# Kernel tuning notes

Hardware: AMD Instinct MI355X
Metric: run time of the kernel (lower is better)

Reference implementation:

```python
"""Hybrid bidirectional encoder trunk (Hymba-style parallel head groups).

Each layer: RMSNorm -> one combined input projection whose columns are split among
  A) chunked gMLP spatial gating (6 heads x 128 ch, 128-position chunks, full 128x128 W_s),
  B) FNet Fourier mixing (4 groups x 128 ch, Re of orthonormal 2-D DFT over (positions, group channels)),
  C) bidirectional S5 diagonal SSM (48 groups x 16 ch, 64 complex states per group, ZOH,
     associative scan each direction, Re(C h) + D u, then GELU + sigmoid GLU),
per-mixer output RMSNorm, concat -> one output projection -> residual; then RMSNorm -> SwiGLU FFN -> residual.
Final RMSNorm. Two request batches share all weights.
Inputs: x_prompt (BATCH, SEQ, D_MODEL), x_sample (DEC_BATCH, DEC_SEQ, D_MODEL).
Outputs: (y_prompt (BATCH, SEQ, D_MODEL), y_sample (DEC_BATCH, DEC_SEQ, D_MODEL)).
"""
import math
import jax, jax.numpy as jnp
from jax import lax

D_MODEL = 2048
BATCH = 4
SEQ = 4096
DEPTH = 2
DEC_BATCH = 2
DEC_SEQ = 4096

MIX_WIDTH = D_MODEL
A_HEADS = 6
A_HEAD_DIM = 128
A_WIDTH = A_HEADS * A_HEAD_DIM
CHUNK = 128
B_HEADS = 4
B_HEAD_DIM = 128
B_WIDTH = B_HEADS * B_HEAD_DIM
C_WIDTH = MIX_WIDTH - A_WIDTH - B_WIDTH
C_GROUP = 16
C_GROUPS = C_WIDTH // C_GROUP
C_STATE = 64
IN_WIDTH = 2 * A_WIDTH + B_WIDTH + C_WIDTH
D_FF = -(-8 * D_MODEL // (3 * 256)) * 256
EPS = 1e-6


def rms_norm(x, g):
    xf = x.astype(jnp.float32)
    y = xf * lax.rsqrt(jnp.mean(xf * xf, axis=-1, keepdims=True) + EPS)
    return (y * g.astype(jnp.float32)).astype(x.dtype)


def gmlp_mixer(z, v_gain, w_s, b_s):
    nb, s, _ = z.shape
    z = jax.nn.gelu(z)
    u, v = jnp.split(z, 2, axis=-1)
    v = rms_norm(v.reshape(nb, s, A_HEADS, A_HEAD_DIM), v_gain.reshape(A_HEADS, A_HEAD_DIM))
    vc = v.reshape(nb, s // CHUNK, CHUNK, A_HEADS, A_HEAD_DIM)
    mixed = jnp.einsum('hqk,bnkhd->bnqhd', w_s, vc) + b_s.T[None, None, :, :, None]
    return u * mixed.reshape(nb, s, A_WIDTH)


def fourier_mixer(z):
    nb, s, _ = z.shape
    zh = z.reshape(nb, s, B_HEADS, B_HEAD_DIM).astype(jnp.float32)
    f = jnp.fft.fft2(zh, axes=(1, 3), norm='ortho').real
    return f.reshape(nb, s, B_WIDTH).astype(z.dtype)


def _complex_diag_scan(a_re, a_im, x_re, x_im, reverse):
    def combine(e1, e2):
        a1r, a1i, x1r, x1i = e1
        a2r, a2i, x2r, x2i = e2
        return (a2r * a1r - a2i * a1i,
                a2r * a1i + a2i * a1r,
                a2r * x1r - a2i * x1i + x2r,
                a2r * x1i + a2i * x1r + x2i)
    ar = jnp.broadcast_to(a_re, x_re.shape)
    ai = jnp.broadcast_to(a_im, x_re.shape)
    _, _, hr, hi = lax.associative_scan(combine, (ar, ai, x_re, x_im), axis=1, reverse=reverse)
    return hr, hi


def s5_mixer(z, lam_re, lam_im, log_step, b_re, b_im, c_re, c_im, d_skip, w_glu, b_glu):
    nb, s, _ = z.shape
    f32 = jnp.float32
    u = z.reshape(nb, s, C_GROUPS, C_GROUP).astype(f32)
    lr = lam_re.astype(f32)
    li = lam_im.astype(f32)
    step = jnp.exp(log_step.astype(f32))[..., None]
    mag = jnp.exp(lr * step)
    ab_re = mag * jnp.cos(li * step)
    ab_im = mag * jnp.sin(li * step)
    den = lr * lr + li * li
    nr = ab_re - 1.0
    q_re = (nr * lr + ab_im * li) / den
    q_im = (ab_im * lr - nr * li) / den
    br = b_re.astype(f32)[None]
    bi = b_im.astype(f32)[None]
    bb_re = q_re[..., None] * br - q_im[..., None] * bi
    bb_im = q_re[..., None] * bi + q_im[..., None] * br
    h_re = 0.0
    h_im = 0.0
    for t, rev in ((0, False), (1, True)):
        xr = jnp.einsum('bsgc,gpc->bsgp', u, bb_re[t])
        xi = jnp.einsum('bsgc,gpc->bsgp', u, bb_im[t])
        hr, hi = _complex_diag_scan(ab_re[t], ab_im[t], xr, xi, rev)
        h_re = h_re + hr
        h_im = h_im + hi
    y = (jnp.einsum('bsgp,gcp->bsgc', h_re, c_re.astype(f32))
         - jnp.einsum('bsgp,gcp->bsgc', h_im, c_im.astype(f32))
         + d_skip.astype(f32).reshape(C_GROUPS, C_GROUP) * u)
    y = jax.nn.gelu(y.reshape(nb, s, C_WIDTH)).astype(z.dtype)
    return y * jax.nn.sigmoid(y @ w_glu + b_glu)


def trunk(x, p):
    for l in range(DEPTH):
        h = rms_norm(x, p['norm1_g'][l])
        zin = h @ p['w_in'][l]
        za = zin[..., :2 * A_WIDTH]
        zb = zin[..., 2 * A_WIDTH:2 * A_WIDTH + B_WIDTH]
        zc = zin[..., 2 * A_WIDTH + B_WIDTH:]
        ya = gmlp_mixer(za, p['a_v_g'][l], p['a_ws'][l], p['a_bs'][l])
        yb = fourier_mixer(zb)
        yc = s5_mixer(zc, p['c_lam_re'][l], p['c_lam_im'][l], p['c_log_step'][l],
                      p['c_b_re'][l], p['c_b_im'][l], p['c_c_re'][l], p['c_c_im'][l],
                      p['c_d'][l], p['c_w_glu'][l], p['c_b_glu'][l])
        og = p['out_norm_g'][l]
        y = jnp.concatenate([
            rms_norm(ya, og[:A_WIDTH]),
            rms_norm(yb, og[A_WIDTH:A_WIDTH + B_WIDTH]),
            rms_norm(yc, og[A_WIDTH + B_WIDTH:])], axis=-1)
        x = x + y @ p['w_out'][l]
        h = rms_norm(x, p['norm2_g'][l])
        x = x + (jax.nn.silu(h @ p['w_gate'][l]) * (h @ p['w_up'][l])) @ p['w_down'][l]
    return rms_norm(x, p['final_g'])


def setup_inputs(seed: int = 0) -> dict:
    key = jax.random.key(seed)
    k = jax.random.split(key, 24)
    f32 = jnp.float32
    nrm = lambda kk, shape, scale: jax.random.normal(kk, shape, f32) * scale
    n_idx = jnp.arange(C_STATE, dtype=f32)
    return {
        'x_prompt': nrm(k[0], (BATCH, SEQ, D_MODEL), 1.0),
        'x_sample': nrm(k[1], (DEC_BATCH, DEC_SEQ, D_MODEL), 1.0),
        'norm1_g': 1.0 + nrm(k[2], (DEPTH, D_MODEL), 0.02),
        'w_in': nrm(k[3], (DEPTH, D_MODEL, IN_WIDTH), D_MODEL ** -0.5),
        'a_v_g': 1.0 + nrm(k[4], (DEPTH, A_WIDTH), 0.02),
        'a_ws': nrm(k[5], (DEPTH, A_HEADS, CHUNK, CHUNK), 0.5 * CHUNK ** -0.5),
        'a_bs': 1.0 + nrm(k[6], (DEPTH, A_HEADS, CHUNK), 0.02),
        'c_lam_re': -0.5 + nrm(k[7], (DEPTH, 2, C_GROUPS, C_STATE), 0.01),
        'c_lam_im': math.pi * n_idx + nrm(k[8], (DEPTH, 2, C_GROUPS, C_STATE), 0.01),
        'c_log_step': jax.random.uniform(k[9], (DEPTH, 2, C_GROUPS), f32, math.log(1e-3), math.log(1e-1)),
        'c_b_re': nrm(k[10], (DEPTH, C_GROUPS, C_STATE, C_GROUP), (2 * C_GROUP) ** -0.5),
        'c_b_im': nrm(k[11], (DEPTH, C_GROUPS, C_STATE, C_GROUP), (2 * C_GROUP) ** -0.5),
        'c_c_re': nrm(k[12], (DEPTH, C_GROUPS, C_GROUP, C_STATE), C_STATE ** -0.5),
        'c_c_im': nrm(k[13], (DEPTH, C_GROUPS, C_GROUP, C_STATE), C_STATE ** -0.5),
        'c_d': nrm(k[14], (DEPTH, C_WIDTH), 1.0),
        'c_w_glu': nrm(k[15], (DEPTH, C_WIDTH, C_WIDTH), C_WIDTH ** -0.5),
        'c_b_glu': nrm(k[16], (DEPTH, C_WIDTH), 0.02),
        'out_norm_g': 1.0 + nrm(k[17], (DEPTH, MIX_WIDTH), 0.02),
        'w_out': nrm(k[18], (DEPTH, MIX_WIDTH, D_MODEL), MIX_WIDTH ** -0.5),
        'norm2_g': 1.0 + nrm(k[19], (DEPTH, D_MODEL), 0.02),
        'w_gate': nrm(k[20], (DEPTH, D_MODEL, D_FF), D_MODEL ** -0.5),
        'w_up': nrm(k[21], (DEPTH, D_MODEL, D_FF), D_MODEL ** -0.5),
        'w_down': nrm(k[22], (DEPTH, D_FF, D_MODEL), D_FF ** -0.5),
        'final_g': 1.0 + nrm(k[23], (D_MODEL,), 0.02),
    }


def reference(x_prompt, x_sample, norm1_g, w_in, a_v_g, a_ws, a_bs, c_lam_re, c_lam_im,
              c_log_step, c_b_re, c_b_im, c_c_re, c_c_im, c_d, c_w_glu, c_b_glu,
              out_norm_g, w_out, norm2_g, w_gate, w_up, w_down, final_g):
    p = dict(norm1_g=norm1_g, w_in=w_in, a_v_g=a_v_g, a_ws=a_ws, a_bs=a_bs,
             c_lam_re=c_lam_re, c_lam_im=c_lam_im, c_log_step=c_log_step,
             c_b_re=c_b_re, c_b_im=c_b_im, c_c_re=c_c_re, c_c_im=c_c_im, c_d=c_d,
             c_w_glu=c_w_glu, c_b_glu=c_b_glu, out_norm_g=out_norm_g, w_out=w_out,
             norm2_g=norm2_g, w_gate=w_gate, w_up=w_up, w_down=w_down, final_g=final_g)
    y_prompt = trunk(x_prompt, p)
    y_sample = trunk(x_sample, p)
    return (y_prompt, y_sample)
```

## Files before the change

kernel.hip:

```cpp
#include <hip/hip_runtime.h>
#include <hip/hip_cooperative_groups.h>
#include <cstdio>
#include <cstdint>
namespace cg = cooperative_groups;

#ifndef MK_ONE_LAUNCH
#define MK_ONE_LAUNCH 1
#endif

#define LAS __attribute__((address_space(3)))
typedef unsigned short bf16_t;
typedef short bf16x8 __attribute__((ext_vector_type(8)));
typedef float f32x4 __attribute__((ext_vector_type(4)));
typedef float f32x2 __attribute__((ext_vector_type(2)));
typedef unsigned u32x4 __attribute__((ext_vector_type(4)));
typedef unsigned u32x2 __attribute__((ext_vector_type(2)));

constexpr int T = 24576, DM = 2048, NBATCH = 6, SEQ = 4096, DFF = 5632, INW = 2816;
constexpr int NGRP = 48, NCHUNK = T / 32;
constexpr float EPS = 1e-6f;
constexpr int NTHREADS = 512;
constexpr int LDS_BYTES = 131072 + 1024;

constexpr size_t WS_WINAC = 0;
constexpr size_t WS_WINBF = WS_WINAC + (size_t)2304 * 2048 * 2;
constexpr size_t WS_WOUT  = WS_WINBF + (size_t)1024 * 2048 * 2;
constexpr size_t WS_WGLU  = WS_WOUT + (size_t)2048 * 2048 * 2;
constexpr size_t WS_WS    = WS_WGLU + (size_t)768 * 768 * 2;
constexpr size_t WS_WGU   = WS_WS + (size_t)6 * 128 * 128 * 2;
constexpr size_t WS_WDOWN = WS_WGU + (size_t)11264 * 2048 * 2;
constexpr size_t WS_DFT   = WS_WDOWN + (size_t)2048 * 5632 * 2;
constexpr size_t WS_VT    = WS_DFT;
constexpr size_t WS_D256  = WS_DFT + (size_t)49152 * 512 * 2;
constexpr size_t WS_AL    = WS_DFT + (size_t)4096 * 8192 * 2;
constexpr size_t WS_APW   = WS_AL + (size_t)48 * 2 * 64 * 2 * 4;
constexpr size_t WS_KT    = WS_APW + (size_t)48 * 2 * 33 * 64 * 2 * 4;
constexpr size_t WS_SLOT1 = WS_KT + (size_t)48 * 2 * 32 * 256 * 4;
constexpr size_t WS_ACT   = WS_SLOT1 + (size_t)T * 2048 * 2;
constexpr size_t WS_ZINA  = WS_ACT;
constexpr size_t WS_ZFT   = WS_ZINA + (size_t)T * 1536 * 2;
constexpr size_t WS_YCPRE = WS_ZFT;
constexpr size_t WS_UCAT  = WS_ZFT + (size_t)512 * 49152 * 2;
constexpr size_t WS_XS    = WS_UCAT + (size_t)48 * 768 * 768 * 2;
constexpr size_t WS_TE    = WS_XS + (size_t)48 * 768 * 256 * 4;
constexpr size_t WS_GM    = WS_TE + (size_t)48 * 512 * 768 * 2;
constexpr size_t WS_MIXEND = WS_GM + (size_t)48 * 256 * 512 * 2;
constexpr size_t WS_HID   = WS_ACT;
constexpr size_t WS_CTL   = WS_ACT + (size_t)T * 5632 * 2;
constexpr size_t WS_END   = WS_CTL + 256;
static_assert(WS_MIXEND <= WS_CTL, "mixer buffers must fit under the FFN hidden buffer");

struct Args { const float* in[24]; float* out; unsigned char* ws; int ph_lo, ph_hi; };

__device__ __forceinline__ int tid_l() { int t = threadIdx.x; asm volatile("" : "+v"(t)); return t; }
__device__ __forceinline__ unsigned cvt_pk_bf16(float lo, float hi) { unsigned r; asm("v_cvt_pk_bf16_f32 %0, %1, %2" : "=v"(r) : "v"(lo), "v"(hi)); return r; }
__device__ __forceinline__ float bf_lo(unsigned w) { return __uint_as_float(w << 16); }
__device__ __forceinline__ float bf_hi(unsigned w) { return __uint_as_float(w & 0xffff0000u); }
__device__ __forceinline__ bf16_t f2bf(float f) { return (bf16_t)(cvt_pk_bf16(f, 0.f) & 0xffffu); }
__device__ __forceinline__ float sigmoid_f(float v) { return __builtin_amdgcn_rcpf(1.0f + __builtin_amdgcn_exp2f(-1.4426950409f * v)); }
__device__ __forceinline__ float gelu_tanh(float x) { const float z = x * (1.5957691216f + 0.0713548163f * x * x); return x * sigmoid_f(z); }
__device__ __forceinline__ float wave_sum(float v) {
#pragma unroll
    for (int o = 32; o >= 1; o >>= 1) v += __shfl_xor(v, o);
    return v;
}

namespace pg8 {
constexpr int BM = 256, BK = 64, HALF = 128, HTB = HALF * BK * 2, STAGE_BYTES = 8 * HTB, NXCD = 8, WGM = 8;
__device__ __forceinline__ int lds_byte(int r, int c) { const int st = (r >> 4) * 2 + (c >> 5), rr = r & 15, cc = c & 31, ob = rr * 64 + cc * 2; return st * 1024 + (ob ^ (((ob >> 9) & 1) << 5)); }
__device__ __forceinline__ void stage_rc(int b, int& R, int& C) { const int st = b / 1024, sb = b % 1024, swz = sb ^ (((sb >> 9) & 1) << 5); R = (st >> 1) * 16 + swz / 64; C = (st & 1) * 32 + (swz % 64) / 2; }
__device__ __forceinline__ int perm32(int rho) { const int n = rho >> 4, i = rho & 15; return 8 * (i >> 2) + 4 * n + (i & 3); }

struct Unit { const char* A; const char* B; int pm, pn, grp; };
struct Sched {
    const char* A; const char* B; long gsA, gsB; int lda, ldb, nM, nN, nG, G, c, bmap, wgm;
    __device__ __forceinline__ bool next(int i, Unit& u) const {
        const int nwg = nM * nN;
        const long L = (long)i * G + c; if (c < 0 || L >= (long)nwg * nG) return false;
        const int grp = (int)(L / nwg); int wgid = (int)(L - (long)grp * nwg);
        { const int q = nwg / NXCD, r = nwg % NXCD, xcd = wgid % NXCD, off = wgid / NXCD; wgid = (xcd < r ? xcd * (q + 1) : r * (q + 1) + (xcd - r) * q) + off; }
        const int nig = wgm * nN, gid = wgid / nig, fm = gid * wgm, gsz = (nM - fm) < wgm ? (nM - fm) : wgm;
        u.pm = fm + ((wgid % nig) % gsz); u.pn = (wgid % nig) / gsz; u.grp = grp;
        u.A = A + (size_t)grp * gsA + (size_t)u.pm * 512 * lda; u.B = B + (size_t)grp * gsB + (bmap ? (size_t)((u.pn >> 4) * 4096 + (u.pn & 15) * 16) * 2 * ldb : (size_t)u.pn * 512 * ldb);
        return true;
    }
};

template <class Epi>
__device__ __forceinline__ void gemm_phase(LAS unsigned char* lds, const Sched& S, const int K, const Epi& E) {
    int tid = threadIdx.x; asm volatile("" : "+v"(tid));
    const int wid = __builtin_amdgcn_readfirstlane(tid >> 6), lane = tid & 63, wr = wid >> 2, wc = wid & 3, fr = lane & 15, fq = lane >> 4;
    const int nt = K / BK;
    unsigned voffA[2], voffB[2];
#pragma unroll
    for (int i = 0; i < 2; ++i) { int R, C; stage_rc(tid * 16 + i * 8192, R, C); const int Rb = Epi::PERM ? ((R & ~31) + perm32(R & 31)) : R;
        const int RbT = Epi::BMAP ? ((Rb >> 4) + 256 * (Rb & 15)) : Rb;
        voffA[i] = (unsigned)(R * S.lda + C) * 2u; voffB[i] = (unsigned)(RbT * S.ldb + C) * 2u; }
    const size_t kstep = (size_t)(BK * 2);
    const size_t hstepA = (size_t)HALF * S.lda * 2, hstepB = (size_t)(Epi::BMAP ? 8 : HALF) * S.ldb * 2;
    const unsigned ldsw = (unsigned)wid * 1024u;
    const int aoff = lds_byte(wr * 64 + fr, fq * 8), boff = lds_byte(wc * 32 + fr, fq * 8);
#define PG8_SA(b, h) (((b) * 2 + (h)) * HTB)
#define PG8_SB(b, h) ((4 + (b) * 2 + (h)) * HTB)
#define PG8_STAGE(bufoff, gbase, voff) do { _Pragma("unroll") for (int _i = 0; _i < 2; ++_i) \
        __builtin_amdgcn_global_load_lds((const unsigned*)((const char*)(gbase) + (voff)[_i]), (LAS unsigned*)(lds + (bufoff) + ldsw + _i * 8192), 16, 0, 0); } while (0)
#define PG8_LDA(dst, b, h) do { _Pragma("unroll") for (int m = 0; m < 4; ++m) _Pragma("unroll") for (int k = 0; k < 2; ++k) dst[m][k] = *(const LAS bf16x8*)(lds + PG8_SA(b, h) + aoff + m * 2048 + k * 1024); } while (0)
#define PG8_LDB(dst, b, h) do { _Pragma("unroll") for (int n = 0; n < 2; ++n) _Pragma("unroll") for (int k = 0; k < 2; ++k) dst[n][k] = *(const LAS bf16x8*)(lds + PG8_SB(b, h) + boff + n * 2048 + k * 1024); } while (0)
#define PG8_MMA(ai, bj, At, Bt) do { __builtin_amdgcn_s_setprio(1); _Pragma("unroll") for (int m = 0; m < 4; ++m) _Pragma("unroll") for (int n = 0; n < 2; ++n) _Pragma("unroll") for (int k = 0; k < 2; ++k) \
        acc[ai][bj][m][n] = __builtin_amdgcn_mfma_f32_16x16x32_bf16(Bt[n][k], At[m][k], acc[ai][bj][m][n], 0, 0, 0); __builtin_amdgcn_s_setprio(0); } while (0)
#define PG8_WAIT_V(n) asm volatile("s_waitcnt vmcnt(" #n ")" ::: "memory")
#define PG8_WAIT_L(n) asm volatile("s_waitcnt lgkmcnt(" #n ")" ::: "memory")
#define PG8_BAR __builtin_amdgcn_s_barrier()
#define PG8_SCHED __builtin_amdgcn_sched_barrier(0)
    Unit cur, nxt; int ui = 0;
    if (!S.next(0, cur)) return;
    f32x4 acc[2][2][4][2];
#pragma unroll
    for (int a = 0; a < 2; ++a)
#pragma unroll
        for (int b = 0; b < 2; ++b)
#pragma unroll
            for (int m = 0; m < 4; ++m)
#pragma unroll
                for (int n = 0; n < 2; ++n) acc[a][b][m][n] = (f32x4){0.f, 0.f, 0.f, 0.f};
    bf16x8 At[4][2], B0[2][2], B1[2][2];
    const char* cA = cur.A; const char* cB = cur.B;
    PG8_STAGE(PG8_SB(0, 0), cB, voffB); PG8_STAGE(PG8_SB(0, 1), cB + hstepB, voffB); PG8_STAGE(PG8_SA(0, 0), cA, voffA); PG8_STAGE(PG8_SA(0, 1), cA + hstepA, voffA);
    if (wr == 1) PG8_BAR;
    PG8_WAIT_V(2); PG8_BAR;
    PG8_STAGE(PG8_SB(1, 0), cB + kstep, voffB); PG8_STAGE(PG8_SA(1, 0), cA + kstep, voffA); PG8_STAGE(PG8_SB(1, 1), cB + hstepB + kstep, voffB);
    PG8_WAIT_V(6); PG8_BAR;
    for (;;) {
        const bool has_next = S.next(ui + 1, nxt);
        const char* nA = has_next ? nxt.A : cA; const char* nB = has_next ? nxt.B : cB;
        for (int t = 0; t < nt; t += 2) {
            const bool last = (t == nt - 2);
            const char* a1 = cA + (size_t)(t + 1) * kstep;
            const char* a2 = last ? nA : cA + (size_t)(t + 2) * kstep; const char* b2 = last ? nB : cB + (size_t)(t + 2) * kstep;
            const char* a3 = a2 + kstep; const char* b3 = b2 + kstep;
            PG8_LDB(B0, 0, 0); PG8_LDB(B1, 0, 1); PG8_SCHED; PG8_LDA(At, 0, 0); PG8_STAGE(PG8_SA(1, 1), a1 + hstepA, voffA);
            PG8_WAIT_V(8); PG8_WAIT_L(0); PG8_BAR; PG8_MMA(0, 0, At, B0); PG8_MMA(0, 1, At, B1); PG8_BAR; PG8_SCHED;
            PG8_LDA(At, 0, 1); PG8_STAGE(PG8_SB(0, 0), b2, voffB); PG8_STAGE(PG8_SB(0, 1), b2 + hstepB, voffB); PG8_STAGE(PG8_SA(0, 0), a2, voffA);
            PG8_WAIT_V(8); PG8_WAIT_L(0); PG8_BAR; PG8_MMA(1, 0, At, B0); PG8_MMA(1, 1, At, B1); PG8_BAR; PG8_SCHED;
            PG8_LDB(B0, 1, 0); PG8_LDB(B1, 1, 1); PG8_SCHED; PG8_LDA(At, 1, 0); PG8_STAGE(PG8_SA(0, 1), a2 + hstepA, voffA);
            PG8_WAIT_V(8); PG8_WAIT_L(0); PG8_BAR; PG8_MMA(0, 0, At, B0); PG8_MMA(0, 1, At, B1); PG8_BAR; PG8_SCHED;
            PG8_LDA(At, 1, 1); PG8_STAGE(PG8_SB(1, 0), b3, voffB); PG8_STAGE(PG8_SB(1, 1), b3 + hstepB, voffB); PG8_STAGE(PG8_SA(1, 0), a3, voffA);
            PG8_WAIT_V(8); PG8_WAIT_L(0); PG8_BAR; PG8_MMA(1, 0, At, B0); PG8_MMA(1, 1, At, B1); PG8_BAR; PG8_SCHED;
        }
        if (wr == 0) PG8_BAR;
        E(acc, cur, wr, wc, fr, fq);
        if (!has_next) break;
#pragma unroll
        for (int a = 0; a < 2; ++a)
#pragma unroll
            for (int b = 0; b < 2; ++b)
#pragma unroll
                for (int m = 0; m < 4; ++m)
#pragma unroll
                    for (int n = 0; n < 2; ++n) acc[a][b][m][n] = (f32x4){0.f, 0.f, 0.f, 0.f};
        cur = nxt; cA = nA; cB = nB; ++ui;
        if (wr == 1) PG8_BAR;
    }
    PG8_WAIT_V(0);
    PG8_BAR;
#undef PG8_SA
#undef PG8_SB
#undef PG8_STAGE
#undef PG8_LDA
#undef PG8_LDB
#undef PG8_MMA
#undef PG8_WAIT_V
#undef PG8_WAIT_L
#undef PG8_BAR
#undef PG8_SCHED
}
}
using pg8::Unit;
typedef const f32x4 (&AccRef)[2][2][4][2];

__device__ __forceinline__ u32x4 pack8(f32x4 v0, f32x4 v1) { u32x4 w; w.x = cvt_pk_bf16(v0[0], v0[1]); w.y = cvt_pk_bf16(v0[2], v0[3]); w.z = cvt_pk_bf16(v1[0], v1[1]); w.w = cvt_pk_bf16(v1[2], v1[3]); return w; }
__device__ __forceinline__ f32x4 gelu4(f32x4 v) { return (f32x4){gelu_tanh(v[0]), gelu_tanh(v[1]), gelu_tanh(v[2]), gelu_tanh(v[3])}; }

struct EpiWin { static constexpr bool PERM = true; static constexpr int BMAP = 0; bf16_t* zina; bf16_t* ucat;
    __device__ __forceinline__ void operator()(AccRef acc, const Unit& u, int wr, int wc, int fr, int fq) const {
        const int row0 = u.pm * 256 + wr * 64 + fr;
        if (u.pn < 6) {
            const int col0 = u.pn * 256 + wc * 32 + 8 * fq;
#pragma unroll
            for (int ai = 0; ai < 2; ++ai)
#pragma unroll
                for (int m = 0; m < 4; ++m) { bf16_t* rowp = zina + (size_t)(row0 + ai * 128 + m * 16) * 1536 + col0;
#pragma unroll
                    for (int bj = 0; bj < 2; ++bj) *(u32x4*)(rowp + bj * 128) = pack8(gelu4(acc[ai][bj][m][0]), gelu4(acc[ai][bj][m][1])); }
        } else {
            const int cc0 = (u.pn - 6) * 256 + wc * 32 + 8 * fq;
#pragma unroll
            for (int ai = 0; ai < 2; ++ai)
#pragma unroll
                for (int m = 0; m < 4; ++m) { const int t = row0 + ai * 128 + m * 16, n = t >> 5, j = t & 31;
#pragma unroll
                    for (int bj = 0; bj < 2; ++bj) { const int cc = cc0 + bj * 128, g = cc >> 4, c0 = cc & 15;
                        *(u32x4*)(ucat + ((size_t)(g * 768 + n) * 768 + j * 16 + c0)) = pack8(acc[ai][bj][m][0], acc[ai][bj][m][1]); } }
// ... 327 lines not shown
#pragma unroll
        for (int q = 0; q < 4; ++q) {
            const float s0r = zr[q] + zr[8 + q], s0i = zi[q] + zi[8 + q], s1r = zr[q] - zr[8 + q], s1i = zi[q] - zi[8 + q];
            const float s2r = zr[4 + q] + zr[12 + q], s2i = zi[4 + q] + zi[12 + q], s3r = zr[4 + q] - zr[12 + q], s3i = zi[4 + q] - zi[12 + q];
            Ar[q][0] = s0r + s2r; Ai[q][0] = s0i + s2i; Ar[q][2] = s0r - s2r; Ai[q][2] = s0i - s2i;
            Ar[q][1] = s1r - s3i; Ai[q][1] = s1i + s3r; Ar[q][3] = s1r + s3i; Ai[q][3] = s1i - s3r; }
        const float c1 = 0.9238795325f, s1 = 0.3826834324f, c2 = 0.7071067812f;
#define CMUL(xr, xi, cr, ci) { const float t_ = xr * (cr) - xi * (ci); xi = xr * (ci) + xi * (cr); xr = t_; }
        CMUL(Ar[1][1], Ai[1][1], c1, s1) CMUL(Ar[1][2], Ai[1][2], c2, c2) CMUL(Ar[1][3], Ai[1][3], s1, c1)
        CMUL(Ar[2][1], Ai[2][1], c2, c2) CMUL(Ar[2][2], Ai[2][2], 0.f, 1.f) CMUL(Ar[2][3], Ai[2][3], -c2, c2)
        CMUL(Ar[3][1], Ai[3][1], s1, c1) CMUL(Ar[3][2], Ai[3][2], -c2, c2) CMUL(Ar[3][3], Ai[3][3], -c1, -s1)
#undef CMUL
        float xr[16], xi[16];
#pragma unroll
        for (int r = 0; r < 4; ++r) {
            const float s0r = Ar[0][r] + Ar[2][r], s0i = Ai[0][r] + Ai[2][r], s1r = Ar[0][r] - Ar[2][r], s1i = Ai[0][r] - Ai[2][r];
            const float s2r = Ar[1][r] + Ar[3][r], s2i = Ai[1][r] + Ai[3][r], s3r = Ar[1][r] - Ar[3][r], s3i = Ai[1][r] - Ai[3][r];
            xr[r] = s0r + s2r; xi[r] = s0i + s2i; xr[r + 8] = s0r - s2r; xi[r + 8] = s0i - s2i;
            xr[r + 4] = s1r - s3i; xi[r + 4] = s1i + s3r; xr[r + 12] = s1r + s3i; xi[r + 12] = s1i - s3r; }
        const int b = task >> 9, gc = task & 511;
        bf16_t* dst = vt + ((size_t)(b * 16) * 512 + gc) * 512 + n1;
#pragma unroll
        for (int k2 = 0; k2 < 16; ++k2) { const int idx = (n1 * k2) & 4095; const float c = tw[2 * idx], sn = tw[2 * idx + 1];
            dst[(size_t)k2 * 512 * 512] = f2bf(xr[k2] * c - xi[k2] * sn); dst[(size_t)k2 * 512 * 512 + 256] = f2bf(xr[k2] * sn + xi[k2] * c); }
    }
    __syncthreads();
}

template <int MODE>
__device__ __forceinline__ void rms_rows(const float* xp, const float* xs, float* xres, const float* gain, bf16_t* outb, int bx, int G) {
    const int tid = tid_l(), lane = tid & 63, wave = tid >> 6;
    f32x4 gv[8];
#pragma unroll
    for (int it = 0; it < 8; ++it) gv[it] = *(const f32x4*)(gain + it * 256 + lane * 4);
    for (int row = (bx * 8 + wave) * 2; row < T; row += G * 16) {
        f32x4 v[2][8]; float ss[2] = {0.f, 0.f};
#pragma unroll
        for (int rr = 0; rr < 2; ++rr) { const int r_ = row + rr;
            const float* src = MODE == 0 ? (r_ < 16384 ? xp + (size_t)r_ * 2048 : xs + (size_t)(r_ - 16384) * 2048) : xres + (size_t)r_ * 2048;
#pragma unroll
            for (int it = 0; it < 8; ++it) v[rr][it] = *(const f32x4*)(src + it * 256 + lane * 4); }
#pragma unroll
        for (int rr = 0; rr < 2; ++rr) {
#pragma unroll
            for (int it = 0; it < 8; ++it) ss[rr] += v[rr][it][0] * v[rr][it][0] + v[rr][it][1] * v[rr][it][1] + v[rr][it][2] * v[rr][it][2] + v[rr][it][3] * v[rr][it][3];
            ss[rr] = wave_sum(ss[rr]); }
#pragma unroll
        for (int rr = 0; rr < 2; ++rr) { const float r = 1.0f / sqrtf(ss[rr] * (1.0f / 2048.0f) + EPS);
#pragma unroll
            for (int it = 0; it < 8; ++it) {
                const f32x4 o = v[rr][it] * r * gv[it];
                if (MODE == 2) *(f32x4*)(xres + (size_t)(row + rr) * 2048 + it * 256 + lane * 4) = o;
                else { u32x2 w; w.x = cvt_pk_bf16(o[0], o[1]); w.y = cvt_pk_bf16(o[2], o[3]); *(u32x2*)(outb + (size_t)(row + rr) * 2048 + it * 256 + lane * 4) = w; }
            } }
    }
}

__device__ __forceinline__ void outnorm_rows(bf16_t* y, const float* og, int bx, int G) {
    const int tid = tid_l(), lane = tid & 63, wave = tid >> 6;
    for (int row = (bx * 8 + wave) * 2; row < T; row += G * 16) {
        u32x4 w[2][4]; float ss[2][3];
#pragma unroll
        for (int rr = 0; rr < 2; ++rr)
#pragma unroll
            for (int it = 0; it < 4; ++it) w[rr][it] = *(const u32x4*)(y + (size_t)(row + rr) * 2048 + (it * 64 + lane) * 8);
#pragma unroll
        for (int rr = 0; rr < 2; ++rr) { ss[rr][0] = 0.f; ss[rr][1] = 0.f; ss[rr][2] = 0.f;
#pragma unroll
            for (int it = 0; it < 4; ++it) { const int ch = it * 64 + lane; float s = 0.f;
#pragma unroll
                for (int q = 0; q < 4; ++q) { const float a0 = bf_lo(w[rr][it][q]), a1 = bf_hi(w[rr][it][q]); s += a0 * a0 + a1 * a1; }
                const int seg = ch < 96 ? 0 : (ch < 160 ? 1 : 2);
                ss[rr][0] += seg == 0 ? s : 0.f; ss[rr][1] += seg == 1 ? s : 0.f; ss[rr][2] += seg == 2 ? s : 0.f; }
            ss[rr][0] = wave_sum(ss[rr][0]); ss[rr][1] = wave_sum(ss[rr][1]); ss[rr][2] = wave_sum(ss[rr][2]); }
#pragma unroll
        for (int rr = 0; rr < 2; ++rr) {
            const float r0 = 1.0f / sqrtf(ss[rr][0] * (1.0f / 768.0f) + EPS), r1 = 1.0f / sqrtf(ss[rr][1] * (1.0f / 512.0f) + EPS), r2 = 1.0f / sqrtf(ss[rr][2] * (1.0f / 768.0f) + EPS);
#pragma unroll
            for (int it = 0; it < 4; ++it) { const int ch = it * 64 + lane; const float r = ch < 96 ? r0 : (ch < 160 ? r1 : r2);
                const f32x4 g0 = *(const f32x4*)(og + ch * 8), g1 = *(const f32x4*)(og + ch * 8 + 4);
                const u32x4 ww = w[rr][it];
                u32x4 o; o.x = cvt_pk_bf16(bf_lo(ww.x) * r * g0[0], bf_hi(ww.x) * r * g0[1]); o.y = cvt_pk_bf16(bf_lo(ww.y) * r * g0[2], bf_hi(ww.y) * r * g0[3]);
                o.z = cvt_pk_bf16(bf_lo(ww.z) * r * g1[0], bf_hi(ww.z) * r * g1[1]); o.w = cvt_pk_bf16(bf_lo(ww.w) * r * g1[2], bf_hi(ww.w) * r * g1[3]);
                *(u32x4*)(y + (size_t)(row + rr) * 2048 + ch * 8) = o; } }
    }
}

__device__ __forceinline__ void gmlp_task(LAS unsigned char* lds, const bf16_t* zina, const bf16_t* wsb, const float* vg, const float* bs, bf16_t* y, int task) {
    const int tid = tid_l(), lane = tid & 63, wid = tid >> 6, fr = lane & 15, fq = lane >> 4;
    const int cidx = task / 6, h = task - cidx * 6, t0 = cidx * 128;
    LAS bf16_t* vT = (LAS bf16_t*)lds;
    { const int k = tid >> 2, dq = (tid & 3) * 32;
      const bf16_t* src = zina + (size_t)(t0 + k) * 1536 + 768 + h * 128 + dq;
      u32x4 w[4]; float ss = 0.f;
#pragma unroll
      for (int q = 0; q < 4; ++q) { w[q] = *(const u32x4*)(src + q * 8);
#pragma unroll
          for (int e = 0; e < 4; ++e) { const float a0 = bf_lo(w[q][e]), a1 = bf_hi(w[q][e]); ss += a0 * a0 + a1 * a1; } }
      ss += __shfl_xor(ss, 1); ss += __shfl_xor(ss, 2);
      const float r = 1.0f / sqrtf(ss * (1.0f / 128.0f) + EPS);
#pragma unroll
      for (int q = 0; q < 4; ++q)
#pragma unroll
          for (int e = 0; e < 4; ++e) { const int d = dq + q * 8 + e * 2;
              vT[d * 136 + k] = f2bf(bf_lo(w[q][e]) * r * vg[h * 128 + d]); vT[(d + 1) * 136 + k] = f2bf(bf_hi(w[q][e]) * r * vg[h * 128 + d + 1]); } }
    __syncthreads();
    const int q0 = (wid >> 1) * 32, d0 = (wid & 1) * 64;
    f32x4 acc[2][4];
#pragma unroll
    for (int mq = 0; mq < 2; ++mq)
#pragma unroll
        for (int nd = 0; nd < 4; ++nd) acc[mq][nd] = (f32x4){0.f, 0.f, 0.f, 0.f};
#pragma unroll
    for (int ks = 0; ks < 4; ++ks) {
        bf16x8 af[2], bfr[4];
#pragma unroll
        for (int mq = 0; mq < 2; ++mq) af[mq] = *(const bf16x8*)(wsb + (size_t)(h * 128 + q0 + mq * 16 + fr) * 128 + ks * 32 + fq * 8);
#pragma unroll
        for (int nd = 0; nd < 4; ++nd) bfr[nd] = *(const LAS bf16x8*)(vT + (d0 + nd * 16 + fr) * 136 + ks * 32 + fq * 8);
#pragma unroll
        for (int mq = 0; mq < 2; ++mq)
#pragma unroll
            for (int nd = 0; nd < 4; ++nd) acc[mq][nd] = __builtin_amdgcn_mfma_f32_16x16x32_bf16(bfr[nd], af[mq], acc[mq][nd], 0, 0, 0);
    }
    u32x2 uq[2][4];
#pragma unroll
    for (int mq = 0; mq < 2; ++mq)
#pragma unroll
        for (int nd = 0; nd < 4; ++nd) uq[mq][nd] = *(const u32x2*)(zina + (size_t)(t0 + q0 + mq * 16 + fr) * 1536 + h * 128 + d0 + nd * 16 + 4 * fq);
#pragma unroll
    for (int mq = 0; mq < 2; ++mq) { const int q = q0 + mq * 16 + fr; const float b = bs[h * 128 + q];
#pragma unroll
        for (int nd = 0; nd < 4; ++nd) { const int d = d0 + nd * 16 + 4 * fq;
            const u32x2 uu = uq[mq][nd];
            const f32x4 m = acc[mq][nd] + b;
            u32x2 o; o.x = cvt_pk_bf16(bf_lo(uu.x) * m[0], bf_hi(uu.x) * m[1]); o.y = cvt_pk_bf16(bf_lo(uu.y) * m[2], bf_hi(uu.y) * m[3]);
            *(u32x2*)(y + (size_t)(t0 + q) * 2048 + h * 128 + d) = o; } }
    __syncthreads();
}

__device__ __forceinline__ void carry_scan(const float* xs, const float* ALp, bf16_t* ucat, int bx) {
    const int idx = bx * NTHREADS + tid_l();
    if (idx >= 48 * 6 * 128) return;
    const int p = idx & 63, dir = (idx >> 6) & 1, b = (idx >> 7) % 6, g = idx / 768;
    const f32x2 aL = *(const f32x2*)(ALp + ((g * 2 + dir) * 64 + p) * 2);
    float hr = 0.f, hi = 0.f;
#pragma unroll 32
    for (int s = 0; s < 128; ++s) { const int c = dir == 0 ? s : 127 - s; const size_t chunk = (size_t)g * 768 + b * 128 + c;
        const f32x2 x = *(const f32x2*)(xs + chunk * 256 + dir * 128 + p * 2);
        *(unsigned*)(ucat + chunk * 768 + 512 + dir * 128 + p * 2) = cvt_pk_bf16(hr, hi);
        const float nr = aL.x * hr - aL.y * hi + x.x, ni = aL.x * hi + aL.y * hr + x.y; hr = nr; hi = ni; }
}

__device__ __forceinline__ void grid_bar(unsigned* cnt, unsigned target) {
    asm volatile("s_waitcnt vmcnt(0)" ::: "memory");
    __syncthreads();
    if (threadIdx.x == 0) {
        __builtin_amdgcn_fence(__ATOMIC_RELEASE, "agent");
        asm volatile("s_waitcnt vmcnt(0)" ::: "memory");
        (void)__hip_atomic_fetch_add(cnt, 1u, __ATOMIC_RELAXED, __HIP_MEMORY_SCOPE_AGENT);
        unsigned sp = 0;
        while (__hip_atomic_load(cnt, __ATOMIC_RELAXED, __HIP_MEMORY_SCOPE_AGENT) < target) { __builtin_amdgcn_s_sleep(1); if (++sp > (1u << 22)) break; }
        __builtin_amdgcn_fence(__ATOMIC_ACQUIRE, "agent");
        asm volatile("s_waitcnt vmcnt(0)" ::: "memory");
    }
    __syncthreads();
}

constexpr int N_PHASES = 23;
__global__ void __launch_bounds__(NTHREADS, 2) mega_fwd(Args a) {
    extern __shared__ __attribute__((aligned(16))) unsigned char lds_raw[];
    LAS unsigned char* lds = (LAS unsigned char*)lds_raw;
    cg::grid_group grid = cg::this_grid();
#define WINAC ((bf16_t*)(ws + WS_WINAC))
#define WINBF ((bf16_t*)(ws + WS_WINBF))
#define WOUT  ((bf16_t*)(ws + WS_WOUT))
#define WGLU  ((bf16_t*)(ws + WS_WGLU))
#define WSB   ((bf16_t*)(ws + WS_WS))
#define WGU   ((bf16_t*)(ws + WS_WGU))
#define WDOWN ((bf16_t*)(ws + WS_WDOWN))
#define VT    ((bf16_t*)(ws + WS_VT))
#define D256  ((bf16_t*)(ws + WS_D256))
#define AL    ((float*)(ws + WS_AL))
#define SLOT1 ((bf16_t*)(ws + WS_SLOT1))
#define ZINA  ((bf16_t*)(ws + WS_ZINA))
#define ZFT   ((bf16_t*)(ws + WS_ZFT))
#define YCPRE ((bf16_t*)(ws + WS_YCPRE))
#define UCAT  ((bf16_t*)(ws + WS_UCAT))
#define XS    ((float*)(ws + WS_XS))
#define TE    ((bf16_t*)(ws + WS_TE))
#define GM    ((bf16_t*)(ws + WS_GM))
#define HID   ((bf16_t*)(ws + WS_HID))
    int ph = 0; unsigned nbar = 0;
#define GRID_SYNC() do { if (nbar == 0u) { grid.sync(); } else { grid_bar((unsigned*)(a.ws + WS_CTL), nbar * gridDim.x); } ++nbar; } while (0)
#ifndef ONLY_PH
#define ONLY_PH -1
#endif
#ifndef PROBE_DUP
#define PROBE_DUP -1
#endif
#define PH_BEGIN(k) if ((ONLY_PH < 0 || ONLY_PH == (k)) && ph >= a.ph_lo && ph < a.ph_hi) { const int nrep_ = ((k) == PROBE_DUP) ? 2 : 1; for (int rep_ = 0; rep_ < nrep_; ++rep_) { unsigned char* ws = a.ws; float* X = a.out; int bx = blockIdx.x, G = gridDim.x; asm volatile("; PHASEMARK %4" : "+s"(ws), "+s"(X), "+s"(bx), "+s"(G) : "i"(k));
#define PH_END   if (rep_ + 1 < nrep_) GRID_SYNC(); } if (ph + 1 < a.ph_hi) GRID_SYNC(); } ++ph;

#define FFN_CONVERT(t0, t1) do { if (bx >= 32) { \
        const FfnCtx fc{a.in[20] + (size_t)l * 2048 * DFF, a.in[21] + (size_t)l * 2048 * DFF, a.in[22] + (size_t)l * DFF * 2048, WGU, WDOWN}; \
        transpose_run<SelFfn>(lds, fc, (t0) + bx - 32, (t1), G - 32); } } while (0)
#pragma unroll 1
    for (int l = 0; l < 2; ++l) {
        PH_BEGIN(0)
            for (int g = bx; g < NGRP; g += G) s5_group_a(lds, a, l, g);
            for (int t = G - 1 - bx; t < NGRP * 8; t += G) s5_ktab(lds, a, l, t);
            for (int t = (bx + G - 48) % G; t < 128; t += G) winbf_task(lds, a.in[3] + (size_t)l * 2048 * INW, WINBF, t);
            if (l == 0) d256_gen(D256, bx, G);
            {
                const float* s = a.in[5] + (size_t)l * 6 * 128 * 128;
                for (int i = bx * NTHREADS + tid_l(); i < 6 * 128 * 128 / 2; i += G * NTHREADS) ((unsigned*)WSB)[i] = cvt_pk_bf16(s[2 * i], s[2 * i + 1]);
            }
            {
                const TrDesc td[4] = {
                    {a.in[3] + (size_t)l * 2048 * INW, INW, 2048, 0, 1536, WINAC, 0, 0},
                    {a.in[3] + (size_t)l * 2048 * INW, INW, 2048, 2048, 768, WINAC, 0, 1536},
                    {a.in[18] + (size_t)l * 2048 * 2048, 2048, 2048, 0, 2048, WOUT, 0, 0},
                    {a.in[15] + (size_t)l * 768 * 768, 768, 768, 0, 768, WGLU, 0, 0}};
                const int ntile[4] = {32 * 6, 32 * 3, 32 * 8, 12 * 3};
#pragma unroll
                for (int m = 0; m < 4; ++m) transpose_run<SelOne>(lds, td[m], bx, ntile[m], G);
            }
            if (l == 0) rms_rows<0>(a.in[0], a.in[1], X, a.in[2], SLOT1, bx, G);
            else        rms_rows<1>(nullptr, nullptr, X, a.in[2] + l * 2048, SLOT1, bx, G);
        PH_END
        PH_BEGIN(1)
            { pg8::Sched S{(const char*)SLOT1, (const char*)WINAC, 0, 0, 2048, 2048, T / 256, 9, 1, G, bx, 0, 8}; EpiWin E{ZINA, UCAT}; pg8::gemm_phase(lds, S, 2048, E); }
            { pg8::Sched S{(const char*)WINBF, (const char*)SLOT1, 0, 0, 2048, 2048, 4, T / 256, 1, G, G - 1 - bx, 1, 8}; EpiZft2 E{ZFT}; pg8::gemm_phase(lds, S, 2048, E); }
        PH_END
        PH_BEGIN(2)
            fft16_pass(lds, ZFT, VT, bx, G);
            { pg8::Sched S{(const char*)UCAT, (const char*)GM, (long)768 * 768 * 2, (long)256 * 512 * 2, 768, 512, 3, 1, NGRP, G, bx, 0, 8}; EpiXs E{XS}; pg8::gemm_phase(lds, S, 512, E); }
            for (int t = G - 1 - bx; t < 192 * 6; t += G) gmlp_task(lds, ZINA, WSB, a.in[4] + l * 768, a.in[6] + l * 768, SLOT1, t);
            for (int t = bx; t < NGRP * 4; t += G) s5_te(a, l, t);
        PH_END
        PH_BEGIN(3)
            if (bx < 72) carry_scan(XS, AL, UCAT, bx);
            if (bx >= 64) { pg8::Sched S{(const char*)D256, (const char*)VT, 0, 0, 512, 512, 1, 192, 1, G - 64, bx - 64, 0, 8}; EpiFour2 E{SLOT1}; pg8::gemm_phase(lds, S, 512, E); }
        PH_END
        PH_BEGIN(4)
            { pg8::Sched S{(const char*)UCAT, (const char*)TE, (long)768 * 768 * 2, (long)512 * 768 * 2, 768, 768, 3, 2, NGRP, G, bx, 0, 8}; EpiYc E{YCPRE}; pg8::gemm_phase(lds, S, 768, E); }
            FFN_CONVERT(0, 1056);
        PH_END
        PH_BEGIN(5)
            { pg8::Sched S{(const char*)YCPRE, (const char*)WGLU, 0, 0, 768, 768, T / 256, 3, 1, G, bx, 0, 8}; EpiGlu E{YCPRE, a.in[16] + l * 768, SLOT1}; pg8::gemm_phase(lds, S, 768, E); }
            FFN_CONVERT(1056, 2112);
        PH_END
        PH_BEGIN(6)
            outnorm_rows(SLOT1, a.in[17] + l * 2048, bx, G);
        PH_END
        PH_BEGIN(7)
            { pg8::Sched S{(const char*)SLOT1, (const char*)WOUT, 0, 0, 2048, 2048, T / 256, 8, 1, G, bx, 0, 4}; EpiRes E{X, l == 0 ? a.in[0] : X, (l == 0 ? a.in[1] : X + (size_t)16384 * 2048) - (size_t)16384 * 2048}; pg8::gemm_phase(lds, S, 2048, E); }
        PH_END
        PH_BEGIN(8)
            rms_rows<1>(nullptr, nullptr, X, a.in[19] + l * 2048, SLOT1, bx, G);
        PH_END
        PH_BEGIN(9)
            { pg8::Sched S{(const char*)SLOT1, (const char*)WGU, 0, 0, 2048, 2048, T / 256, 44, 1, G, bx, 0, 4}; EpiSwi E{HID}; pg8::gemm_phase(lds, S, 2048, E); }
        PH_END
        PH_BEGIN(10)
            { pg8::Sched S{(const char*)HID, (const char*)WDOWN, 0, 0, DFF, DFF, T / 256, 8, 1, G, bx, 0, 4}; EpiRes E{X, X, X}; pg8::gemm_phase(lds, S, DFF, E); }
        PH_END
    }
    PH_BEGIN(11)
        rms_rows<2>(nullptr, nullptr, X, a.in[23], nullptr, bx, G);
    PH_END
#undef PH_BEGIN
#undef PH_END
}

extern "C" void kernel_launch(void* const* d_in, const int* in_sizes, int n_in, void* d_out, int out_size, void* d_ws, size_t ws_size, hipStream_t stream) {
    static int grid = 0;
    if (grid == 0) {
        if (n_in != 24 || out_size != T * DM || ws_size < WS_END) { fprintf(stderr, "kernel_launch: unexpected shapes / workspace (n_in %d out %d ws %zu need %zu)\n", n_in, out_size, ws_size, (size_t)WS_END); grid = -1; return; }
        int dev = 0, cus = 0, per_cu = 0;
        if (hipGetDevice(&dev) != hipSuccess || hipDeviceGetAttribute(&cus, hipDeviceAttributeMultiprocessorCount, dev) != hipSuccess) { grid = -1; return; }
        if (hipFuncSetAttribute((const void*)mega_fwd, hipFuncAttributeMaxDynamicSharedMemorySize, LDS_BYTES) != hipSuccess) { fprintf(stderr, "kernel_launch: hipFuncSetAttribute failed\n"); grid = -1; return; }
        if (hipOccupancyMaxActiveBlocksPerMultiprocessor(&per_cu, (const void*)mega_fwd, NTHREADS, LDS_BYTES) != hipSuccess || per_cu < 1) { fprintf(stderr, "kernel_launch: occupancy query says %d\n", per_cu); per_cu = 1; }
        (void)hipGetLastError();
        grid = cus * 1;
    }
    if (grid < 0) return;
    if (hipMemsetAsync((char*)d_ws + WS_CTL, 0, 256, stream) != hipSuccess) { fprintf(stderr, "kernel_launch: memset of the barrier word failed\n"); return; }
    Args a{};
    for (int i = 0; i < 24; ++i) a.in[i] = (const float*)d_in[i];
    a.out = (float*)d_out; a.ws = (unsigned char*)d_ws;
#if MK_ONE_LAUNCH
    a.ph_lo = 0; a.ph_hi = N_PHASES;
    void* args[] = {&a};
    hipError_t e = hipLaunchCooperativeKernel((const void*)mega_fwd, dim3(grid), dim3(NTHREADS), args, LDS_BYTES, stream);
    if (e != hipSuccess) fprintf(stderr, "cooperative launch failed: %s (grid %d)\n", hipGetErrorString(e), grid);
#else
    for (int p = 0; p < N_PHASES; ++p) {
        a.ph_lo = p; a.ph_hi = p + 1;
        hipLaunchKernelGGL(mega_fwd, dim3(grid), dim3(NTHREADS), LDS_BYTES, stream, a);
    }
#endif
}
```

Baseline: 5.151 ms.

## Replace flat grid barrier with hierarchical per-XCD two-level barrier

Swaps the single-counter grid barrier (and the initial cooperative grid.sync) for a two-level barrier. Blocks first count into a counter for their own XCD, found through a hardware register read. One block per XCD then arrives at a top-level counter and releases its siblings through a per-XCD generation word. The aim is to cut atomic contention on one global word across all CUs and the cross-die traffic of many spinning waves, since about 22 grid syncs run per launch. In exchange it adds a startup census of per-XCD block counts, a timeout escape path, and a larger zeroed control region.

```diff
diff --git a/kernel.hip b/kernel.hip
--- a/kernel.hip
+++ b/kernel.hip
@@ -47,7 +47,7 @@
 constexpr size_t WS_MIXEND = WS_GM + (size_t)48 * 256 * 512 * 2;
 constexpr size_t WS_HID   = WS_ACT;
 constexpr size_t WS_CTL   = WS_ACT + (size_t)T * 5632 * 2;
-constexpr size_t WS_END   = WS_CTL + 256;
+constexpr size_t WS_END   = WS_CTL + 16384;
 static_assert(WS_MIXEND <= WS_CTL, "mixer buffers must fit under the FFN hidden buffer");
 
 struct Args { const float* in[24]; float* out; unsigned char* ws; int ph_lo, ph_hi; };
@@ -681,6 +681,67 @@
         const float nr = aL.x * hr - aL.y * hi + x.x, ni = aL.x * hi + aL.y * hr + x.y; hr = nr; hi = ni; }
 }
 
+#define XB_TMO      128
+#define XB_XCNT(j)  (256  + 64 * (j))
+#define XB_XSUB(j)  (1280 + 64 * (j))
+#define XB_XGEN(j)  (2304 + 64 * (j))
+#define XB_TOP      3328
+#define XB_TOPGEN   3392
+#define XCD_BAR_WORDS 3456
+#define XB_SPIN_CAP (1u << 22)
+__device__ __forceinline__ unsigned xb_ld(unsigned* p)              { return __hip_atomic_load(p, __ATOMIC_RELAXED, __HIP_MEMORY_SCOPE_AGENT); }
+__device__ __forceinline__ unsigned xb_add(unsigned* p, unsigned v) { return __hip_atomic_fetch_add(p, v, __ATOMIC_RELAXED, __HIP_MEMORY_SCOPE_AGENT); }
+__device__ __forceinline__ unsigned xb_xcc_id() { return (unsigned)__builtin_amdgcn_s_getreg((3 << 11) | 20) & 0xFu; }
+#define XB_SPIN(cond, bar) do { unsigned _sp = 0; while (cond) { __builtin_amdgcn_s_sleep(1); \
+    if ((++_sp & 255u) == 0u) { if (xb_ld(&(bar)[XB_TMO])) break; if (_sp > XB_SPIN_CAP) { atomicAdd(&(bar)[XB_TMO], 1u); break; } } } } while (0)
+struct XcdBarrier { unsigned* bar; unsigned x; volatile LAS unsigned* st; };
+__device__ __forceinline__ XcdBarrier xcd_barrier_post(unsigned* bar, volatile LAS unsigned* st) {
+    XcdBarrier b; b.bar = bar; b.x = xb_xcc_id(); b.st = st;
+    if (threadIdx.x == 0) (void)xb_add(&bar[XB_XCNT(b.x)], 1u);
+    return b;
+}
+__device__ __forceinline__ void xcd_barrier_complete(unsigned* bar, unsigned x, unsigned& nloc, unsigned& nx) {
+    const unsigned Gt = gridDim.x * gridDim.y * gridDim.z;
+    unsigned sum, cnt, mine, sp = 0u;
+    for (;;) {
+        sum = 0u; cnt = 0u; mine = 0u;
+#pragma unroll
+        for (unsigned j = 0; j < 16; ++j) { const unsigned c = xb_ld(&bar[XB_XCNT(j)]); sum += c; cnt += (c > 0u) ? 1u : 0u; mine = (j == x) ? c : mine; }
+        if (sum == Gt) break;
+        __builtin_amdgcn_s_sleep(1);
+        if ((++sp & 255u) == 0u) { if (xb_ld(&bar[XB_TMO])) break; if (sp > XB_SPIN_CAP) { atomicAdd(&bar[XB_TMO], 1u); break; } }
+    }
+    nloc = mine > 0u ? mine : 1u; nx = cnt > 0u ? cnt : 1u;
+}
+__device__ __forceinline__ void xcd_barrier(const XcdBarrier& b) {
+    asm volatile("s_waitcnt vmcnt(0)" ::: "memory");
+    __syncthreads();
+    if (threadIdx.x == 0) {
+        unsigned* bar = b.bar;
+        __builtin_amdgcn_s_waitcnt(0);
+        unsigned nloc = b.st[0], nx = b.st[1];
+        if (nloc == 0u) { xcd_barrier_complete(bar, b.x, nloc, nx); b.st[0] = nloc; b.st[1] = nx; }
+        const unsigned old = xb_add(&bar[XB_XSUB(b.x)], 1u);
+        const unsigned gen = old / nloc;
+        if (old + 1u == (gen + 1u) * nloc) {
+            __builtin_amdgcn_fence(__ATOMIC_RELEASE, "agent");
+            asm volatile("s_waitcnt vmcnt(0)" ::: "memory");
+            const unsigned og = xb_add(&bar[XB_TOP], 1u);
+            const unsigned tg = og / nx;
+            if (og + 1u == (tg + 1u) * nx) xb_add(&bar[XB_TOPGEN], 1u);
+            else XB_SPIN(xb_ld(&bar[XB_TOPGEN]) == tg, bar);
+            __builtin_amdgcn_fence(__ATOMIC_ACQUIRE, "agent");
+            xb_add(&bar[XB_XGEN(b.x)], 1u);
+            asm volatile("s_waitcnt vmcnt(0)" ::: "memory");
+        } else {
+            XB_SPIN(xb_ld(&bar[XB_XGEN(b.x)]) == gen, bar);
+            __builtin_amdgcn_fence(__ATOMIC_ACQUIRE, "agent");
+            asm volatile("s_waitcnt vmcnt(0)" ::: "memory");
+        }
+    }
+    __syncthreads();
+}
+
 __device__ __forceinline__ void grid_bar(unsigned* cnt, unsigned target) {
     asm volatile("s_waitcnt vmcnt(0)" ::: "memory");
     __syncthreads();
@@ -721,7 +782,11 @@
 #define GM    ((bf16_t*)(ws + WS_GM))
 #define HID   ((bf16_t*)(ws + WS_HID))
     int ph = 0; unsigned nbar = 0;
-#define GRID_SYNC() do { if (nbar == 0u) { grid.sync(); } else { grid_bar((unsigned*)(a.ws + WS_CTL), nbar * gridDim.x); } ++nbar; } while (0)
+    volatile LAS unsigned* xst = (volatile LAS unsigned*)(lds + 131072);
+    if (threadIdx.x == 0) { xst[0] = 0u; xst[1] = 0u; }
+    __syncthreads();
+    const XcdBarrier xbar = xcd_barrier_post((unsigned*)(a.ws + WS_CTL), xst);
+#define GRID_SYNC() do { if (a.ph_lo > 4096) { grid.sync(); } else { xcd_barrier(xbar); } ++nbar; } while (0)
 #ifndef ONLY_PH
 #define ONLY_PH -1
 #endif
@@ -815,7 +880,7 @@
         grid = cus * 1;
     }
     if (grid < 0) return;
-    if (hipMemsetAsync((char*)d_ws + WS_CTL, 0, 256, stream) != hipSuccess) { fprintf(stderr, "kernel_launch: memset of the barrier word failed\n"); return; }
+    if (hipMemsetAsync((char*)d_ws + WS_CTL, 0, 16384, stream) != hipSuccess) { fprintf(stderr, "kernel_launch: memset of the barrier word failed\n"); return; }
     Args a{};
     for (int i = 0; i < 24; ++i) a.in[i] = (const float*)d_in[i];
     a.out = (float*)d_out; a.ws = (unsigned char*)d_ws;
```

After: 4.929 ms. -4.3%, faster.
